# Optimization experiments

Hardware: AMD Instinct MI355X
Metric: run time of the kernel (lower is better)

Reference implementation:

```python
"""Hybrid bidirectional encoder trunk: 4 interleaved residual layers.

Layer i uses token mixer (i mod 3) alone, then a dense SwiGLU channel mixer;
every sub-layer is pre-RMSNorm with a residual add.
  mixer 0 (A): short gated convolution  y = W_out(B * conv3(C * h)),  [B|C|h] = W_in x
  mixer 1 (B): 2-D neighbourhood attention on a (ROWS x 64) token grid,
               window min(8,ROWS) x 16 clamped at borders, QK-norm, per-head
               learned 2-D relative-position bias
  mixer 2 (C): Hyena order-2 gated long convolution with implicit, two-sided
               (bidirectional) filters of length L applied via rfft/irfft at 2L
Input  x: (BATCH, SEQ, D_MODEL) float32
Output  : (BATCH, SEQ, D_MODEL)
"""
import math
import jax, jax.numpy as jnp
from jax import lax
import numpy as np

D_MODEL = 1024
BATCH = 16
SEQ = 2048
DEPTH = 4

N_MIXERS = 3
N_A_LAYERS = (DEPTH + 2) // 3
N_B_LAYERS = (DEPTH + 1) // 3
N_C_LAYERS = DEPTH // 3

RMS_EPS = 1e-6
CONV_W = 3

NA_HEAD_DIM = 64
NA_HEADS = D_MODEL // NA_HEAD_DIM
GRID_W = 64
NA_MAX_ROWS = 8
NA_COLS = 16
NA_QCOLS = 16
NA_SPAN = NA_QCOLS + NA_COLS

HYENA_ORDER = 2
HYENA_BANDS = 16
HYENA_EMB = 1 + 2 * HYENA_BANDS
HYENA_FILTER_HIDDEN = 64
HYENA_DECAY_TARGET = 1e-2
HYENA_FAST_DECAY = 0.3
HYENA_SLOW_DECAY = 1.5

FFN_HIDDEN = ((8 * D_MODEL + 3 * 256 - 1) // (3 * 256)) * 256


def rmsnorm(x, g):
    xf = x.astype(jnp.float32)
    y = xf * lax.rsqrt(jnp.mean(xf * xf, axis=-1, keepdims=True) + RMS_EPS)
    return (y * g.astype(jnp.float32)).astype(x.dtype)


def depthwise_conv3(x, w, b=None):
    c = x.shape[-1]
    y = lax.conv_general_dilated(
        x, w.astype(x.dtype)[:, None, :], (1,), ((CONV_W // 2, CONV_W // 2),),
        dimension_numbers=('NWC', 'WIO', 'NWC'), feature_group_count=c)
    return y if b is None else y + b.astype(x.dtype)


def short_conv_mixer(h, w_in, conv_w, w_out):
    b_gate, c_gate, u = jnp.split(h @ w_in, 3, axis=-1)
    return (b_gate * depthwise_conv3(c_gate * u, conv_w)) @ w_out


def na_column_tables():
    cb = np.arange(GRID_W // NA_QCOLS)
    starts = np.clip(cb * NA_QCOLS - NA_COLS // 2, 0, GRID_W - NA_SPAN)
    key_col = starts[:, None] + np.arange(NA_SPAN)
    q_col = cb[:, None] * NA_QCOLS + np.arange(NA_QCOLS)
    col_start = np.clip(q_col - NA_COLS // 2, 0, GRID_W - NA_COLS)
    kc = key_col[:, None, :]
    valid = (kc >= col_start[:, :, None]) & (kc < col_start[:, :, None] + NA_COLS)
    dc_idx = np.clip(kc - q_col[:, :, None] + NA_COLS - 1, 0, 2 * NA_COLS - 2)
    return key_col, valid, dc_idx


def neighborhood_attention(h, w_qkv, q_g, k_g, rpb, w_out):
    bsz, seq, d = h.shape
    rows = seq // GRID_W
    wr = min(NA_MAX_ROWS, rows)
    q, k, v = jnp.split(h @ w_qkv, 3, axis=-1)
    grid = (bsz, rows, GRID_W, NA_HEADS, NA_HEAD_DIM)
    q = rmsnorm(q.reshape(grid), q_g)
    k = rmsnorm(k.reshape(grid), k_g)
    v = v.reshape(grid)
    key_col, valid, dc_idx = na_column_tables()
    ncb = key_col.shape[0]
    scale = NA_HEAD_DIM ** -0.5
    neg = jnp.finfo(jnp.float32).min
    mask = valid[None, None, :, :, None, :]

    def row_block(r):
        rs = jnp.clip(r - wr // 2, 0, rows - wr)
        q_r = lax.dynamic_index_in_dim(q, r, axis=1, keepdims=False)
        q_r = q_r.reshape(bsz, ncb, NA_QCOLS, NA_HEADS, NA_HEAD_DIM)
        k_r = lax.dynamic_slice_in_dim(k, rs, wr, axis=1)[:, :, key_col]
        v_r = lax.dynamic_slice_in_dim(v, rs, wr, axis=1)[:, :, key_col]
        s = jnp.einsum('bnqhd,brnkhd->bhnqrk', q_r, k_r).astype(jnp.float32) * scale
        dr_idx = rs + jnp.arange(wr) - r + NA_MAX_ROWS - 1
        bias = rpb[:, dr_idx[None, None, :, None], dc_idx[:, :, None, :]]
        s = jnp.where(mask, s + bias.astype(jnp.float32)[None], neg)
        p = jax.nn.softmax(s.reshape(s.shape[:4] + (wr * NA_SPAN,)), axis=-1)
        p = p.reshape(s.shape).astype(v.dtype)
        o = jnp.einsum('bhnqrk,brnkhd->bnqhd', p, v_r)
        return o.reshape(bsz, GRID_W, d)

    o = lax.map(row_block, jnp.arange(rows))
    return o.transpose(1, 0, 2, 3).reshape(bsz, seq, d) @ w_out


def hyena_filters(seq, w1, b1, w2, b2, w3, freq):
    f32 = jnp.float32
    t = jnp.linspace(0.0, 1.0, seq, dtype=f32)[:, None]
    bands = jnp.linspace(1e-4, HYENA_BANDS - 1, HYENA_BANDS, dtype=f32)
    ang = (2.0 * math.pi) * jnp.arange(seq, dtype=f32)[:, None] / seq * bands
    z = jnp.concatenate([t, jnp.cos(ang), -jnp.sin(ang)], axis=-1)
    fr = freq.astype(f32)
    hid = jnp.sin(fr * (z @ w1.astype(f32) + b1.astype(f32)))
    hid = jnp.sin(fr * (hid @ w2.astype(f32) + b2.astype(f32)))
    filt = (hid @ w3.astype(f32)).reshape(seq, HYENA_ORDER, 2, D_MODEL)
    lt = math.log(HYENA_DECAY_TARGET)
    deltas = jnp.abs(jnp.linspace(lt / HYENA_SLOW_DECAY, lt / HYENA_FAST_DECAY, D_MODEL, dtype=f32))
    filt = filt * jnp.exp(-t * deltas)[:, None, None, :]
    fwd, rev = filt[:, :, 0], filt[:, :, 1]
    h_full = jnp.concatenate([fwd[:1] + rev[:1], fwd[1:], jnp.zeros_like(fwd[:1]), rev[:0:-1]], axis=0)
    h_full = h_full / jnp.sum(jnp.abs(h_full), axis=0, keepdims=True)
    return jnp.fft.rfft(h_full, axis=0)


def hyena_mixer(h, w_in, short_w, short_b, f_w1, f_b1, f_w2, f_b2, f_w3, f_freq, f_skip, w_out):
    seq = h.shape[1]
    v, x1, x2 = jnp.split(depthwise_conv3(h @ w_in, short_w, short_b), 3, axis=-1)
    h_freq = hyena_filters(seq, f_w1, f_b1, f_w2, f_b2, f_w3, f_freq)

    def long_conv(u, n):
        uf = u.astype(jnp.float32)
        y = jnp.fft.irfft(jnp.fft.rfft(uf, n=2 * seq, axis=1) * h_freq[:, n], n=2 * seq, axis=1)[:, :seq]
        return (y + uf * f_skip[n].astype(jnp.float32)).astype(u.dtype)

    z = x1 * long_conv(v, 0)
    z = x2 * long_conv(z, 1)
    return z @ w_out


def swiglu(h, w13, w2):
    g, u = jnp.split(h @ w13, 2, axis=-1)
    return (jax.nn.silu(g) * u) @ w2


def setup_inputs(seed: int = 0) -> dict:
    key = jax.random.key(seed)
    ks = jax.random.split(key, 24)
    f32 = jnp.float32

    def nrm(k, shape, fan_in):
        return jax.random.normal(k, shape, f32) * (fan_in ** -0.5)

    def gain(k, shape):
        return 1.0 + 0.02 * jax.random.normal(k, shape, f32)

    def small(k, shape, s=0.02):
        return s * jax.random.normal(k, shape, f32)

    D = D_MODEL
    return {
        'x': jax.random.normal(ks[0], (BATCH, SEQ, D), f32),
        'norm_mix_g': gain(ks[1], (DEPTH, D)),
        'norm_ffn_g': gain(ks[2], (DEPTH, D)),
        'a_w_in': nrm(ks[3], (N_A_LAYERS, D, 3 * D), D),
        'a_conv_w': nrm(ks[4], (N_A_LAYERS, CONV_W, D), CONV_W),
        'a_w_out': nrm(ks[5], (N_A_LAYERS, D, D), D),
        'b_w_qkv': nrm(ks[6], (N_B_LAYERS, D, 3 * D), D),
        'b_q_norm_g': gain(ks[7], (N_B_LAYERS, NA_HEAD_DIM)),
        'b_k_norm_g': gain(ks[8], (N_B_LAYERS, NA_HEAD_DIM)),
        'b_rpb': small(ks[9], (N_B_LAYERS, NA_HEADS, 2 * NA_MAX_ROWS - 1, 2 * NA_COLS - 1)),
        'b_w_out': nrm(ks[10], (N_B_LAYERS, D, D), D),
        'c_w_in': nrm(ks[11], (N_C_LAYERS, D, 3 * D), D),
        'c_short_w': nrm(ks[12], (N_C_LAYERS, CONV_W, 3 * D), CONV_W),
        'c_short_b': small(ks[13], (N_C_LAYERS, 3 * D)),
        'c_f_w1': nrm(ks[14], (N_C_LAYERS, HYENA_EMB, HYENA_FILTER_HIDDEN), HYENA_EMB),
        'c_f_b1': small(ks[15], (N_C_LAYERS, HYENA_FILTER_HIDDEN)),
        'c_f_w2': nrm(ks[16], (N_C_LAYERS, HYENA_FILTER_HIDDEN, HYENA_FILTER_HIDDEN), HYENA_FILTER_HIDDEN),
        'c_f_b2': small(ks[17], (N_C_LAYERS, HYENA_FILTER_HIDDEN)),
        'c_f_w3': nrm(ks[18], (N_C_LAYERS, HYENA_FILTER_HIDDEN, HYENA_ORDER * 2 * D), HYENA_FILTER_HIDDEN),
        'c_f_freq': gain(ks[19], (N_C_LAYERS, HYENA_FILTER_HIDDEN)),
        'c_f_skip': small(ks[20], (N_C_LAYERS, HYENA_ORDER, D), 0.5),
        'c_w_out': nrm(ks[21], (N_C_LAYERS, D, D), D),
        'f_w13': nrm(ks[22], (DEPTH, D, 2 * FFN_HIDDEN), D),
        'f_w2': nrm(ks[23], (DEPTH, FFN_HIDDEN, D), FFN_HIDDEN),
    }


def reference(x, norm_mix_g, norm_ffn_g, a_w_in, a_conv_w, a_w_out,
              b_w_qkv, b_q_norm_g, b_k_norm_g, b_rpb, b_w_out,
              c_w_in, c_short_w, c_short_b, c_f_w1, c_f_b1, c_f_w2, c_f_b2,
              c_f_w3, c_f_freq, c_f_skip, c_w_out, f_w13, f_w2):
    ia = ib = ic = 0
    for i in range(DEPTH):
        h = rmsnorm(x, norm_mix_g[i])
        kind = i % N_MIXERS
        if kind == 0:
            y = short_conv_mixer(h, a_w_in[ia], a_conv_w[ia], a_w_out[ia])
            ia += 1
        elif kind == 1:
            y = neighborhood_attention(h, b_w_qkv[ib], b_q_norm_g[ib], b_k_norm_g[ib], b_rpb[ib], b_w_out[ib])
            ib += 1
        else:
            y = hyena_mixer(h, c_w_in[ic], c_short_w[ic], c_short_b[ic], c_f_w1[ic], c_f_b1[ic],
                            c_f_w2[ic], c_f_b2[ic], c_f_w3[ic], c_f_freq[ic], c_f_skip[ic], c_w_out[ic])
            ic += 1
        x = x + y
        x = x + swiglu(rmsnorm(x, norm_ffn_g[i]), f_w13[i], f_w2[i])
    return x
```

## Files before the change

### kernel.hip

```cpp
#include <hip/hip_runtime.h>
#include <hip/hip_cooperative_groups.h>
#include <cstdio>
#include <cstdint>
namespace cg = cooperative_groups;
namespace pg8 {
#define PG8_LAS __attribute__((address_space(3)))
typedef unsigned short bf16_t;
typedef short bf16x8 __attribute__((ext_vector_type(8)));
typedef float f32x4 __attribute__((ext_vector_type(4)));
typedef unsigned u32x4 __attribute__((ext_vector_type(4)));
constexpr int BM = 256, BK = 64, HALF = 128, HTB = HALF * BK * 2  , STAGE_BYTES = 8 * HTB, NXCD = 8, WGM = 8;

__host__ __device__ __forceinline__ int lds_byte(int r, int c) { const int st = (r >> 4) * 2 + (c >> 5), rr = r & 15, cc = c & 31, ob = rr * 64 + cc * 2; return st * 1024 + (ob ^ (((ob >> 9) & 1) << 5)); }
__host__ __device__ __forceinline__ void stage_rc(int b, int& R, int& C) { const int st = b / 1024, sb = b % 1024, swz = sb ^ (((sb >> 9) & 1) << 5); R = (st >> 1) * 16 + swz / 64; C = (st & 1) * 32 + (swz % 64) / 2; }
__host__ __device__ __forceinline__ int perm32(int rho) { const int n = rho >> 4, i = rho & 15; return 8 * (i >> 2) + 4 * n + (i & 3); }

struct Unit { int pm, pn, idx; };
struct Gemm { const bf16_t* A; const bf16_t* Bt; int M, N, K; };

struct StaticOrder {
    int nM, nN, nwg, G, c;
    __host__ __device__ void init(int M, int N, int G_, int c_) { nM = M / BM; nN = N / BM; nwg = nM * nN; G = G_; c = c_; }
    __host__ __device__ bool next(int i, Unit& u) const {
        const long L = (long)i * G + c; if (L >= nwg) return false;
// ... 272 lines not shown
    nloc = mine > 0u ? mine : 1u; nx = cnt > 0u ? cnt : 1u;
}

__device__ __forceinline__ void xcd_barrier(const XcdBarrier& b) {
    asm volatile("s_waitcnt vmcnt(0)" ::: "memory");
    __syncthreads();
    if (threadIdx.x == 0) {
        unsigned* bar = b.bar;
        __builtin_amdgcn_s_waitcnt(0);
        unsigned nloc = b.st[0], nx = b.st[1];
        if (nloc == 0u) { xcd_barrier_complete(bar, b.x, nloc, nx); b.st[0] = nloc; b.st[1] = nx; }
        const unsigned old = xb_add(&bar[XB_XSUB(b.x)], 1u);
        const unsigned gen = old / nloc;
        if (old + 1u == (gen + 1u) * nloc) {
            __builtin_amdgcn_fence(__ATOMIC_RELEASE, "agent");
            asm volatile("s_waitcnt vmcnt(0)" ::: "memory");
            const unsigned og = xb_add(&bar[XB_TOP], 1u);
            const unsigned tg = og / nx;
            if (og + 1u == (tg + 1u) * nx) xb_add(&bar[XB_TOPGEN], 1u);
            else XB_SPIN(xb_ld(&bar[XB_TOPGEN]) == tg, bar);
            __builtin_amdgcn_fence(__ATOMIC_ACQUIRE, "agent");
            xb_add(&bar[XB_XGEN(b.x)], 1u);
            asm volatile("s_waitcnt vmcnt(0)" ::: "memory");
        } else {
            XB_SPIN(xb_ld(&bar[XB_XGEN(b.x)]) == gen, bar);
            __builtin_amdgcn_fence(__ATOMIC_ACQUIRE, "agent");
            asm volatile("s_waitcnt vmcnt(0)" ::: "memory");
        }
    }
    __syncthreads();
}

__device__ __forceinline__ void transpose_item(const float* __restrict__ W, int K, int N, const float* __restrict__ gain, bf16* WT, int dst_row0, LAS float* scr, int k0, int n0, int lane) {
    float tv[32];
#pragma unroll
    for (int i = 0; i < 32; ++i) { const int kk = 2 * i + (lane >> 5); tv[i] = W[(size_t)(k0 + kk) * N + n0 + (lane & 31)]; }
#pragma unroll
    for (int i = 0; i < 32; ++i) { const int kk = 2 * i + (lane >> 5); float v = tv[i]; if (gain) v *= gain[k0 + kk]; scr[kk * 33 + (lane & 31)] = v; }
    LDS_WAIT();
    const int c = lane & 7;
#pragma unroll
    for (int j = 0; j < 4; ++j) { const int n = (lane >> 3) + 8 * j; const LAS float* s = scr + (8 * c) * 33 + n;
        v4u o; o.x = pk2(s[0 * 33], s[1 * 33]); o.y = pk2(s[2 * 33], s[3 * 33]); o.z = pk2(s[4 * 33], s[5 * 33]); o.w = pk2(s[6 * 33], s[7 * 33]);
        *(v4u*)(WT + (size_t)(dst_row0 + n) * K + k0 + 8 * c) = o; }
    LDS_WAIT();
}

struct Args { const float* in[24]; float* out; unsigned char* ws; int ph_lo, ph_hi; };

__device__ __forceinline__ void phase_prologue(const Args& a, LAS unsigned char* lds, int gw, int ngw, int wave, int lane) {
    LAS float* scr = (LAS float*)(lds + wave * 16384);
    constexpr int I_IN = 16 * 96, I_OUT = 16 * 32, I_13 = 16 * 176, I_2 = 44 * 32, I_L = I_IN + I_OUT + I_13 + I_2;
    for (int it = gw; it < NLAYER * I_L; it += ngw) {
        const int L = it / I_L; int r = it - L * I_L;
        const float* win = (L == 1) ? a.in[6] : (L == 2) ? a.in[11] : (L == 0 ? a.in[3] : a.in[3] + (size_t)DM * NQKV);
        const float* wout = (L == 1) ? a.in[10] : (L == 2) ? a.in[21] : (L == 0 ? a.in[5] : a.in[5] + (size_t)DM * DM);
        bf16* wl = (bf16*)(a.ws + WS_W + (size_t)L * W_LAYER);
        if (r < I_IN) { const int kb = r / 96, nb = r % 96; transpose_item(win, DM, NQKV, a.in[1] + L * DM, wl + W_IN / 2, 32 * nb, scr, 64 * kb, 32 * nb, lane); continue; }
        r -= I_IN;
        if (r < I_OUT) { const int kb = r / 32, nb = r % 32; transpose_item(wout, DM, DM, nullptr, wl + W_OUT / 2, 32 * nb, scr, 64 * kb, 32 * nb, lane); continue; }
        r -= I_OUT;
        if (r < I_13) { const int kb = r / 176, nb = r % 176, n0 = 32 * nb, half = n0 / FFH, j = n0 % FFH, dst = 256 * (j / 128) + 128 * half + (j % 128);
            transpose_item(a.in[22] + (size_t)L * DM * NW13, DM, NW13, a.in[2] + L * DM, wl + W_13 / 2, dst, scr, 64 * kb, n0, lane); continue; }
        r -= I_13;
        { const int kb = r / 32, nb = r % 32; transpose_item(a.in[23] + (size_t)L * FFH * DM, FFH, DM, nullptr, wl + W_2 / 2, 32 * nb, scr, 64 * kb, 32 * nb, lane); }
    }
    const float* w1 = a.in[14]; const float* b1 = a.in[15]; const float* w2 = a.in[16]; const float* b2 = a.in[17]; const float* fr = a.in[19];
    float* hid = (float*)(a.ws + WS_HID);
    for (int t = gw; t < SEQ; t += ngw) {
        float zv = 0.f;
        if (lane == 0) zv = (float)t / (float)(SEQ - 1);
        else if (lane <= 32) { const int k = (lane - 1) & 15; const float band = 1e-4f + (float)k * ((15.0f - 1e-4f) / 15.0f);
            const float ang = ((6.283185307179586f * (float)t) / (float)SEQ) * band; zv = (lane <= 16) ? cosf(ang) : -sinf(ang); }
        float a1 = b1[lane];
        for (int e = 0; e < 33; ++e) a1 += __shfl(zv, e) * w1[e * 64 + lane];
        const float f = fr[lane];
        const float h1 = sinf(f * a1);
        float a2 = b2[lane];
        for (int i = 0; i < 64; ++i) a2 += __shfl(h1, i) * w2[i * 64 + lane];
        hid[t * 64 + lane] = sinf(f * a2);
    }
}

__device__ __forceinline__ void phase_filters(const Args& a, int gw, int ngw, int lane) {
    const float* hid = (const float*)(a.ws + WS_HID); const float* w3 = a.in[18]; bf16* KF = (bf16*)(a.ws + WS_KF);
    for (int p = gw; p < 2 * DM; p += ngw) {
        const int o = p >> 10, d = p & 1023, cf = o * 2048 + d, cr = cf + 1024;
        const float delta = 4.605170185988091f * (1.0f / 1.5f + (float)d * ((1.0f / 0.3f - 1.0f / 1.5f) / 1023.0f));
        float inv = 0.f;
        bf16* kf = KF + (size_t)p * KF_LEN;
        float wf[64], wr[64];
#pragma unroll
        for (int j = 0; j < 64; ++j) { wf[j] = w3[(size_t)j * 4096 + cf]; wr[j] = w3[(size_t)j * 4096 + cr]; }
#pragma unroll 1
        for (int pass = 0; pass < 2; ++pass) {
            float asum = 0.f;
#pragma unroll 1
            for (int it = 0; it < 32; ++it) {
                const int t = lane + 64 * it; const f32x4* hr = (const f32x4*)(hid + t * 64);
                float af = 0.f, ar = 0.f;
#pragma unroll
                for (int j4 = 0; j4 < 16; ++j4) { const f32x4 h = hr[j4];
                    af += h[0] * wf[4 * j4] + h[1] * wf[4 * j4 + 1] + h[2] * wf[4 * j4 + 2] + h[3] * wf[4 * j4 + 3];
                    ar += h[0] * wr[4 * j4] + h[1] * wr[4 * j4 + 1] + h[2] * wr[4 * j4 + 2] + h[3] * wr[4 * j4 + 3]; }
                const float dec = __expf(-((float)t / (float)(SEQ - 1)) * delta);
                af *= dec; ar *= dec;
                if (pass == 0) asum += (t == 0) ? fabsf(af + ar) : (fabsf(af) + fabsf(ar));
                else { if (t == 0) kf[2048] = f2bf((af + ar) * inv); else { kf[2048 - t] = f2bf(af * inv); kf[2048 + t] = f2bf(ar * inv); } }
            }
            if (pass == 0) inv = 1.0f / wave_sum(asum);
        }
        if (lane < 17) kf[lane == 0 ? 0 : 4095 + lane] = 0;
    }
}

__device__ __forceinline__ void phase_norm0(const float* __restrict__ x, bf16* __restrict__ xn, float* __restrict__ ss, int gw, int ngw, int lane) {
    for (int m = gw; m < MTOK; m += ngw) {
        const f32x4* xr = (const f32x4*)(x + (size_t)m * DM) + lane;
        f32x4 v[4]; float s = 0.f;
#pragma unroll
        for (int j = 0; j < 4; ++j) { v[j] = xr[64 * j]; s += (v[j].x * v[j].x + v[j].y * v[j].y) + (v[j].z * v[j].z + v[j].w * v[j].w); }
        s = wave_sum(s);
        if (lane < 16) ss[(size_t)m * 16 + lane] = (lane == 0) ? s : 0.f;
        unsigned long long* o8 = (unsigned long long*)(xn + (size_t)m * DM) + lane;
#pragma unroll
        for (int j = 0; j < 4; ++j) o8[64 * j] = (unsigned long long)pk2(v[j].x, v[j].y) | ((unsigned long long)pk2(v[j].z, v[j].w) << 32);
    }
}

__device__ __forceinline__ void fill_row_scales(const pg8::StaticOrder& S, const float* ss, LAS float* rst, int tid) {
    for (int idx = tid; idx < 11 * 256; idx += NTHREADS) { pg8::Unit u; if (!S.next(idx >> 8, u)) break; rst[idx] = pg8::row_rscale(ss, u.pm * 256 + (idx & 255)); }
    __syncthreads();
}

__device__ __forceinline__ void phase_shortconv(const bf16* __restrict__ big, const float* __restrict__ cw, bf16* __restrict__ outp, int gtid, int ngt) {
    for (int idx = gtid; idx < MTOK * 128; idx += ngt) {
        const int m = idx >> 7, d0 = (idx & 127) * 8, t = m & (SEQ - 1);
        const bf16* row = big + (size_t)m * NQKV + d0;
        const v4u bv = *(const v4u*)row, c1 = *(const v4u*)(row + DM), u1 = *(const v4u*)(row + 2 * DM);
        v4u c0 = {0u, 0u, 0u, 0u}, u0 = c0, c2 = c0, u2 = c0;
        if (t > 0) { c0 = *(const v4u*)(row - NQKV + DM); u0 = *(const v4u*)(row - NQKV + 2 * DM); }
        if (t < SEQ - 1) { c2 = *(const v4u*)(row + NQKV + DM); u2 = *(const v4u*)(row + NQKV + 2 * DM); }
        const f32x4 wa0 = *(const f32x4*)(cw + d0), wa1 = *(const f32x4*)(cw + d0 + 4), wb0 = *(const f32x4*)(cw + DM + d0), wb1 = *(const f32x4*)(cw + DM + d0 + 4),
                    wc0 = *(const f32x4*)(cw + 2 * DM + d0), wc1 = *(const f32x4*)(cw + 2 * DM + d0 + 4);
        v4u o;
#pragma unroll
        for (int k = 0; k < 4; ++k) {
            const float w0l = (k < 2) ? wa0[2 * k] : wa1[2 * k - 4], w0h = (k < 2) ? wa0[2 * k + 1] : wa1[2 * k - 3];
            const float w1l = (k < 2) ? wb0[2 * k] : wb1[2 * k - 4], w1h = (k < 2) ? wb0[2 * k + 1] : wb1[2 * k - 3];
            const float w2l = (k < 2) ? wc0[2 * k] : wc1[2 * k - 4], w2h = (k < 2) ? wc0[2 * k + 1] : wc1[2 * k - 3];
            const float lo = bflo(bv[k]) * (w0l * (bflo(c0[k]) * bflo(u0[k])) + w1l * (bflo(c1[k]) * bflo(u1[k])) + w2l * (bflo(c2[k]) * bflo(u2[k])));
            const float hi = bfhi(bv[k]) * (w0h * (bfhi(c0[k]) * bfhi(u0[k])) + w1h * (bfhi(c1[k]) * bfhi(u1[k])) + w2h * (bfhi(c2[k]) * bfhi(u2[k])));
            o[k] = pk2(lo, hi);
        }
        *(v4u*)(outp + (size_t)m * DM + d0) = o;
    }
}

__device__ __forceinline__ void norm_frag(const v4u r0, const v4u r1, const LAS float* g, int quad, float extra, bf16x8& f0, bf16x8& f1) {
    float x[16];
#pragma unroll
    for (int k = 0; k < 4; ++k) { x[2 * k] = bflo(r0[k]); x[2 * k + 1] = bfhi(r0[k]); x[8 + 2 * k] = bflo(r1[k]); x[9 + 2 * k] = bfhi(r1[k]); }
    float ss = 0.f;
#pragma unroll
    for (int k = 0; k < 16; ++k) ss += x[k] * x[k];
    ss += __shfl_xor(ss, 16); ss += __shfl_xor(ss, 32);
    const float r = rsqrtf(ss * (1.0f / 64.0f) + RMS_EPS) * extra;
    v4u o0, o1;
#pragma unroll
    for (int k = 0; k < 4; ++k) { o0[k] = pk2c(x[2 * k] * r * g[8 * quad + 2 * k], x[2 * k + 1] * r * g[8 * quad + 2 * k + 1]);
        o1[k] = pk2c(x[8 + 2 * k] * r * g[32 + 8 * quad + 2 * k], x[9 + 2 * k] * r * g[32 + 8 * quad + 2 * k + 1]); }
    f0 = __builtin_bit_cast(bf16x8, o0); f1 = __builtin_bit_cast(bf16x8, o1);
}

constexpr int AR_SLOT = 16640, AR_V = 8192, AR_RK = 16384, AR_NSLOT = 9, AR_RPB = AR_NSLOT * AR_SLOT, AR_G = AR_RPB + 1920;
__device__ __forceinline__ int ar_off(int k, int c) { return k * 128 + ((c ^ (k & 7)) << 4); }

constexpr int A3_NSLOT = 8, A3_RPB = A3_NSLOT * AR_SLOT, A3_G = A3_RPB + 1920, A3_CMB = A3_G + 256, A3_CMB_BYTES = 4608;
static_assert(A3_CMB + 4 * A3_CMB_BYTES <= MISC_OFF, "attention LDS map");
__device__ __forceinline__ void phase_natten3(const bf16* qkv, const float* qg, const float* kg, const float* rpb, const float* kss, bf16* outp, LAS unsigned char* lds, int vcu, int G, int wave, int lane, int tid) {
    LAS float* rpb_l = (LAS float*)(lds + A3_RPB); LAS float* g_l = (LAS float*)(lds + A3_G);
    const int n = lane & 15, quad = lane >> 4, qq = (lane >> 2) & 3, p = lane & 3;
    const int cb = wave & 3, kh = wave >> 2;
    LAS unsigned char* cmb = lds + A3_CMB + cb * A3_CMB_BYTES;
    const int lk = (tid >> 3) & 63, lc = tid & 7;
    for (int unit = vcu; unit < NB * 16; unit += G) {
        const int b = unit >> 4, h = unit & 15;
        const bf16* kvbase = qkv + (size_t)b * SEQ * NQKV + DM + h * 64 + lc * 8 + (size_t)lk * NQKV;
        const float* ksbase = kss + (size_t)(2 * h) * MTOK + (size_t)b * SEQ + tid;
        __syncthreads();
        for (int i = tid; i < 15 * 31; i += NTHREADS) rpb_l[i] = rpb[h * (15 * 31) + i];
        if (tid < 64) g_l[tid] = qg[tid] * kg[tid];
        {   v4u rk_[8], rv_[8]; float rs_[8];
#pragma unroll
            for (int rho = 0; rho < 8; ++rho) { const bf16* pp = kvbase + (size_t)rho * 64 * NQKV; rk_[rho] = *(const v4u*)pp; rv_[rho] = *(const v4u*)(pp + DM);
                rs_[rho] = (tid < 64) ? ksbase[rho * 64] + ksbase[MTOK + rho * 64] : 0.f; }
// ... 175 lines not shown
#pragma unroll
        for (int k = 0; k < 8; ++k) { const int c = tid + 512 * k; *(LAS v4u*)(lds + (c >> 8) * U_STRIDE + 16 * (c & 255)) = ur[k]; }
        hyena_put_filter(lds, f0, tid);
        const HyFilt f1 = hyena_fetch_filter(KF + (size_t)(DM + d) * KF_LEN, tid);
        v2u xx[16];
#pragma unroll
        for (int ti = 0; ti < 16; ++ti) xx[ti] = *(const v2u*)(X1T + ((size_t)d * NB + n) * SEQ + 256 * wave + 16 * ti + 4 * quad);
        f32x4 acc[16];
        hyena_conv(lds, acc, toep0, uaddr0);
        const float sk0 = skip[d], sk1 = skip[DM + d];
        v2u z[16];
#pragma unroll
        for (int ti = 0; ti < 16; ++ti) { const int t = 256 * wave + 16 * ti + 4 * quad;
            const v2u vv = *(const LAS v2u*)(lds + n * U_STRIDE + 2 * t);
            const float z0 = bflo(xx[ti].x) * (acc[ti][0] + sk0 * bflo(vv.x)), z1 = bfhi(xx[ti].x) * (acc[ti][1] + sk0 * bfhi(vv.x));
            const float z2 = bflo(xx[ti].y) * (acc[ti][2] + sk0 * bflo(vv.y)), z3 = bfhi(xx[ti].y) * (acc[ti][3] + sk0 * bfhi(vv.y));
            z[ti].x = pk2(z0, z1); z[ti].y = pk2(z2, z3); }
        __syncthreads();
#pragma unroll
        for (int ti = 0; ti < 16; ++ti) { const int t = 256 * wave + 16 * ti + 4 * quad; *(LAS v2u*)(lds + n * U_STRIDE + 2 * t) = z[ti]; }
        hyena_put_filter(lds, f1, tid);
        if (d + G < DM) { const v4u* src = (const v4u*)(VT + (size_t)(d + G) * NB * SEQ);
#pragma unroll
            for (int k = 0; k < 8; ++k) ur[k] = src[tid + 512 * k];
            f0 = hyena_fetch_filter(KF + (size_t)(d + G) * KF_LEN, tid); }
        hyena_conv(lds, acc, toep0, uaddr0);
        __syncthreads();
#pragma unroll
        for (int ti = 0; ti < 16; ++ti) { const int t = 256 * wave + 16 * ti + 4 * quad;
            const float o0 = acc[ti][0] + sk1 * bflo(z[ti].x), o1 = acc[ti][1] + sk1 * bfhi(z[ti].x), o2 = acc[ti][2] + sk1 * bflo(z[ti].y), o3 = acc[ti][3] + sk1 * bfhi(z[ti].y);
            v2u w; w.x = pk2(o0, o1); w.y = pk2(o2, o3); *(LAS v2u*)(lds + n * U_STRIDE + 2 * t) = w; }
        __syncthreads();
        {   v4u* dst = (v4u*)vrow;
#pragma unroll
            for (int k = 0; k < 8; ++k) { const int c = tid + 512 * k; dst[c] = *(const LAS v4u*)(lds + (c >> 8) * U_STRIDE + 16 * (c & 255)); } }
        __syncthreads();
    }
}
constexpr int C5_STRIDE = 132;
__device__ __forceinline__ void phase_hyena_post(const bf16* big, const float* sw, const float* sb, const bf16* ZT, bf16* outp, LAS unsigned char* lds, int gw, int ngw, int wave, int lane) {
    LAS unsigned char* scr = lds + wave * 16384;
    for (int id = gw; id < 512 * 16; id += ngw) {
        const int dtile = id & 15, tt = id >> 4, b = tt >> 5, t0 = (tt & 31) * 64, d0 = dtile * 64;
        const int cg = 2 * DM + d0 + lane; const float w0 = sw[cg], w1 = sw[NQKV + cg], w2 = sw[2 * NQKV + cg], bias = sb[cg];
        const bf16* pp = big + (size_t)(b * SEQ + t0) * NQKV + cg;
        unsigned short pr[66];
#pragma unroll
        for (int k = 0; k < 66; ++k) { const int t = t0 - 1 + k; pr[k] = (t >= 0 && t < SEQ) ? pp[(long)(k - 1) * NQKV] : (unsigned short)0; }
        v4u zv[8];
#pragma unroll
        for (int ps = 0; ps < 8; ++ps) { const int dd = ps * 8 + (lane >> 3), part = lane & 7; zv[ps] = *(const v4u*)(ZT + ((size_t)(d0 + dd) * NB + b) * SEQ + t0 + part * 8); }
#pragma unroll
        for (int ps = 0; ps < 8; ++ps) { const int dd = ps * 8 + (lane >> 3), part = lane & 7;
            LAS unsigned* w = (LAS unsigned*)(scr + dd * C5_STRIDE + part * 16); w[0] = zv[ps].x; w[1] = zv[ps].y; w[2] = zv[ps].z; w[3] = zv[ps].w; }
        LDS_WAIT();
        const LAS unsigned short* zr = (const LAS unsigned short*)(scr + lane * C5_STRIDE);
        bf16* op = outp + (size_t)(b * SEQ + t0) * DM + d0 + lane;
#pragma unroll
        for (int k = 0; k < 64; ++k) { const float y = (w0 * bf2f(pr[k]) + w1 * bf2f(pr[k + 1]) + w2 * bf2f(pr[k + 2]) + bias) * bf2f(zr[k]); op[(size_t)k * DM] = f2bf(y); }
        LDS_WAIT();
    }
}

__global__ void __launch_bounds__(NTHREADS, 2) mk_fwd(Args a) {
    extern __shared__ __attribute__((aligned(16))) unsigned char lds_raw[];
    LAS unsigned char* lds = (LAS unsigned char*)lds_raw;
    cg::grid_group grid = cg::this_grid();
    const int tid = threadIdx.x, lane = tid & 63, wave = __builtin_amdgcn_readfirstlane(tid >> 6);
    const int G = gridDim.x, bx = blockIdx.x;
    const int vcu = (G % 8 == 0) ? (bx % 8) * (G / 8) + bx / 8 : bx;
    const int gw = vcu * NWAVES + wave, ngw = G * NWAVES;
    unsigned char* ws = a.ws;
    float* SS = (float*)(ws + WS_SS); bf16* XN = (bf16*)(ws + WS_XN); bf16* VT = (bf16*)(ws + WS_VT); bf16* MIXO = (bf16*)(ws + WS_MIXO); bf16* BIG = (bf16*)(ws + WS_BIG);
    const int lo = a.ph_lo, hi = a.ph_hi; int ph = 0;
    volatile LAS unsigned* MISC = (volatile LAS unsigned*)(lds + MISC_OFF);
    if (tid < 16) MISC[tid] = 0u;
    __syncthreads();
    XcdBarrier xbar = xcd_barrier_post((unsigned*)(ws + WS_BAR), MISC);
#define PH_BEGIN if (ph >= lo && ph < hi) {
#define PH_END   if (ph + 1 < hi) { if (ph == 0) grid.sync(); else xcd_barrier(xbar); } } ++ph;

    PH_BEGIN phase_prologue(a, lds, gw, ngw, wave, lane);
    PH_END
    PH_BEGIN phase_filters(a, gw, ngw, lane); phase_norm0(a.in[0], XN, SS, gw, ngw, lane); PH_END

    { constexpr int L = 0;

        constexpr int kind = L % 3;
        const bf16* wl = (const bf16*)(ws + WS_W + (size_t)L * W_LAYER);
        PH_BEGIN { pg8::Gemm g{XN, wl + W_IN / 2, MTOK, NQKV, DM}; pg8::StaticOrder S; S.init(MTOK, NQKV, G, bx); pg8::EpiBf16PT<(kind == 1)> E{BIG, NQKV, (const LAS float*)(lds + RST_OFF), (float*)(ws + WS_KSS), MTOK}; fill_row_scales(S, SS, (LAS float*)(lds + RST_OFF), tid);
                   pg8::gemm_phase<pg8::EpiBf16PT<(kind == 1)>, pg8::StaticOrder, true, true>(lds, g, S, E);
 } PH_END
        if (kind == 0) {
            PH_BEGIN phase_shortconv(BIG, a.in[4] + (size_t)(L / 3) * 3 * DM, MIXO, vcu * NTHREADS + tid, G * NTHREADS);
            PH_END
        } else if (kind == 1) {
            PH_BEGIN
            phase_natten3(BIG, a.in[7], a.in[8], a.in[9], (const float*)(ws + WS_KSS), MIXO, lds, vcu, G, wave, lane, tid); PH_END
        } else {
            PH_BEGIN phase_hyena_pre(BIG, a.in[12], a.in[13], VT, MIXO, lds, gw, ngw, wave, lane);
            PH_END
            PH_BEGIN
            phase_hyena(VT, MIXO, (const bf16*)(ws + WS_KF), a.in[20], lds, vcu, G, wave, lane, tid); PH_END
            PH_BEGIN phase_hyena_post(BIG, a.in[12], a.in[13], VT, MIXO, lds, gw, ngw, wave, lane);
            PH_END
        }
        PH_BEGIN { pg8::Gemm g{MIXO, wl + W_OUT / 2, MTOK, DM, DM}; pg8::StaticOrder S; S.init(MTOK, DM, G, bx); pg8::EpiResNorm E{a.out, XN, SS, DM};
                   pg8::gemm_phase<pg8::EpiResNorm, pg8::StaticOrder, true, true>(lds, g, S, E); } PH_END
        PH_BEGIN { pg8::Gemm g{XN, wl + W_13 / 2, MTOK, NW13, DM}; pg8::StaticOrder S; S.init(MTOK, NW13, G, bx); pg8::EpiSwiGLU E{BIG, FFH, (const LAS float*)(lds + RST_OFF)}; fill_row_scales(S, SS, (LAS float*)(lds + RST_OFF), tid);
                   pg8::gemm_phase<pg8::EpiSwiGLU, pg8::StaticOrder, true, true>(lds, g, S, E);
 } PH_END
        PH_BEGIN { pg8::Gemm g{BIG, wl + W_2 / 2, MTOK, DM, FFH}; pg8::StaticOrder S; S.init(MTOK, DM, G, bx); pg8::EpiResNormT<(L == NLAYER - 1)> E{a.out, XN, SS, DM};
                   pg8::gemm_phase<pg8::EpiResNormT<(L == NLAYER - 1)>, pg8::StaticOrder, true, true>(lds, g, S, E); } PH_END
        }
    { constexpr int L = 1;

        constexpr int kind = L % 3;
        const bf16* wl = (const bf16*)(ws + WS_W + (size_t)L * W_LAYER);
        PH_BEGIN { pg8::Gemm g{XN, wl + W_IN / 2, MTOK, NQKV, DM}; pg8::StaticOrder S; S.init(MTOK, NQKV, G, bx); pg8::EpiBf16PT<(kind == 1)> E{BIG, NQKV, (const LAS float*)(lds + RST_OFF), (float*)(ws + WS_KSS), MTOK}; fill_row_scales(S, SS, (LAS float*)(lds + RST_OFF), tid);
                   pg8::gemm_phase<pg8::EpiBf16PT<(kind == 1)>, pg8::StaticOrder, true, true>(lds, g, S, E);
 } PH_END
        if (kind == 0) {
            PH_BEGIN phase_shortconv(BIG, a.in[4] + (size_t)(L / 3) * 3 * DM, MIXO, vcu * NTHREADS + tid, G * NTHREADS);
            PH_END
        } else if (kind == 1) {
            PH_BEGIN
            phase_natten3(BIG, a.in[7], a.in[8], a.in[9], (const float*)(ws + WS_KSS), MIXO, lds, vcu, G, wave, lane, tid); PH_END
        } else {
            PH_BEGIN phase_hyena_pre(BIG, a.in[12], a.in[13], VT, MIXO, lds, gw, ngw, wave, lane);
            PH_END
            PH_BEGIN
            phase_hyena(VT, MIXO, (const bf16*)(ws + WS_KF), a.in[20], lds, vcu, G, wave, lane, tid); PH_END
            PH_BEGIN phase_hyena_post(BIG, a.in[12], a.in[13], VT, MIXO, lds, gw, ngw, wave, lane);
            PH_END
        }
        PH_BEGIN { pg8::Gemm g{MIXO, wl + W_OUT / 2, MTOK, DM, DM}; pg8::StaticOrder S; S.init(MTOK, DM, G, bx); pg8::EpiResNorm E{a.out, XN, SS, DM};
                   pg8::gemm_phase<pg8::EpiResNorm, pg8::StaticOrder, true, true>(lds, g, S, E); } PH_END
        PH_BEGIN { pg8::Gemm g{XN, wl + W_13 / 2, MTOK, NW13, DM}; pg8::StaticOrder S; S.init(MTOK, NW13, G, bx); pg8::EpiSwiGLU E{BIG, FFH, (const LAS float*)(lds + RST_OFF)}; fill_row_scales(S, SS, (LAS float*)(lds + RST_OFF), tid);
                   pg8::gemm_phase<pg8::EpiSwiGLU, pg8::StaticOrder, true, true>(lds, g, S, E);
 } PH_END
        PH_BEGIN { pg8::Gemm g{BIG, wl + W_2 / 2, MTOK, DM, FFH}; pg8::StaticOrder S; S.init(MTOK, DM, G, bx); pg8::EpiResNormT<(L == NLAYER - 1)> E{a.out, XN, SS, DM};
                   pg8::gemm_phase<pg8::EpiResNormT<(L == NLAYER - 1)>, pg8::StaticOrder, true, true>(lds, g, S, E); } PH_END
        }
    { constexpr int L = 2;

        constexpr int kind = L % 3;
        const bf16* wl = (const bf16*)(ws + WS_W + (size_t)L * W_LAYER);
        PH_BEGIN { pg8::Gemm g{XN, wl + W_IN / 2, MTOK, NQKV, DM}; pg8::StaticOrder S; S.init(MTOK, NQKV, G, bx); pg8::EpiBf16PT<(kind == 1)> E{BIG, NQKV, (const LAS float*)(lds + RST_OFF), (float*)(ws + WS_KSS), MTOK}; fill_row_scales(S, SS, (LAS float*)(lds + RST_OFF), tid);
                   pg8::gemm_phase<pg8::EpiBf16PT<(kind == 1)>, pg8::StaticOrder, true, true>(lds, g, S, E);
 } PH_END
        if (kind == 0) {
            PH_BEGIN phase_shortconv(BIG, a.in[4] + (size_t)(L / 3) * 3 * DM, MIXO, vcu * NTHREADS + tid, G * NTHREADS);
            PH_END
        } else if (kind == 1) {
            PH_BEGIN
            phase_natten3(BIG, a.in[7], a.in[8], a.in[9], (const float*)(ws + WS_KSS), MIXO, lds, vcu, G, wave, lane, tid); PH_END
        } else {
            PH_BEGIN phase_hyena_pre(BIG, a.in[12], a.in[13], VT, MIXO, lds, gw, ngw, wave, lane);
            PH_END
            PH_BEGIN
            phase_hyena(VT, MIXO, (const bf16*)(ws + WS_KF), a.in[20], lds, vcu, G, wave, lane, tid); PH_END
            PH_BEGIN phase_hyena_post(BIG, a.in[12], a.in[13], VT, MIXO, lds, gw, ngw, wave, lane);
            PH_END
        }
        PH_BEGIN { pg8::Gemm g{MIXO, wl + W_OUT / 2, MTOK, DM, DM}; pg8::StaticOrder S; S.init(MTOK, DM, G, bx); pg8::EpiResNorm E{a.out, XN, SS, DM};
                   pg8::gemm_phase<pg8::EpiResNorm, pg8::StaticOrder, true, true>(lds, g, S, E); } PH_END
        PH_BEGIN { pg8::Gemm g{XN, wl + W_13 / 2, MTOK, NW13, DM}; pg8::StaticOrder S; S.init(MTOK, NW13, G, bx); pg8::EpiSwiGLU E{BIG, FFH, (const LAS float*)(lds + RST_OFF)}; fill_row_scales(S, SS, (LAS float*)(lds + RST_OFF), tid);
// ... 69 lines not shown
```

Baseline: 4.031 ms.

## Stage Hyena filter hidden tiles in LDS and compute filters in one pass

```diff
diff --git a/kernel.hip b/kernel.hip
--- a/kernel.hip
+++ b/kernel.hip
@@ -378,36 +378,46 @@
     }
 }
 
-__device__ __forceinline__ void phase_filters(const Args& a, int gw, int ngw, int lane) {
+__device__ __forceinline__ void phase_filters(const Args& a, LAS unsigned char* lds, int vcu, int G, int wave, int lane, int tid) {
     const float* hid = (const float*)(a.ws + WS_HID); const float* w3 = a.in[18]; bf16* KF = (bf16*)(a.ws + WS_KF);
-    for (int p = gw; p < 2 * DM; p += ngw) {
-        const int o = p >> 10, d = p & 1023, cf = o * 2048 + d, cr = cf + 1024;
+    constexpr int HS = 272;
+    for (int p0 = vcu * NWAVES; p0 < 2 * DM; p0 += G * NWAVES) {
+        const int p = p0 + wave, o = p >> 10, d = p & 1023, cf = o * 2048 + d, cr = cf + 1024;
         const float delta = 4.605170185988091f * (1.0f / 1.5f + (float)d * ((1.0f / 0.3f - 1.0f / 1.5f) / 1023.0f));
-        float inv = 0.f;
         bf16* kf = KF + (size_t)p * KF_LEN;
-        float wf[64], wr[64];
-#pragma unroll
-        for (int j = 0; j < 64; ++j) { wf[j] = w3[(size_t)j * 4096 + cf]; wr[j] = w3[(size_t)j * 4096 + cr]; }
+        LAS float* wcol = (LAS float*)(lds + 17408 + NWAVES * 16384 + wave * 512);
+        wcol[lane] = w3[(size_t)lane * 4096 + cf]; wcol[64 + lane] = w3[(size_t)lane * 4096 + cr];
+        float asum = 0.f;
+        LAS float* vals = (LAS float*)(lds + 17408 + wave * 16384);
+        v4u hreg[2];
+#pragma unroll
+        for (int i = 0; i < 2; ++i) { const int idx = tid + 512 * i; hreg[i] = *(const v4u*)(hid + (size_t)(idx >> 4) * 64 + (idx & 15) * 4); }
 #pragma unroll 1
-        for (int pass = 0; pass < 2; ++pass) {
-            float asum = 0.f;
-#pragma unroll 1
-            for (int it = 0; it < 32; ++it) {
-                const int t = lane + 64 * it; const f32x4* hr = (const f32x4*)(hid + t * 64);
-                float af = 0.f, ar = 0.f;
-#pragma unroll
-                for (int j4 = 0; j4 < 16; ++j4) { const f32x4 h = hr[j4];
-                    af += h[0] * wf[4 * j4] + h[1] * wf[4 * j4 + 1] + h[2] * wf[4 * j4 + 2] + h[3] * wf[4 * j4 + 3];
-                    ar += h[0] * wr[4 * j4] + h[1] * wr[4 * j4 + 1] + h[2] * wr[4 * j4 + 2] + h[3] * wr[4 * j4 + 3]; }
-                const float dec = __expf(-((float)t / (float)(SEQ - 1)) * delta);
-                af *= dec; ar *= dec;
-                if (pass == 0) asum += (t == 0) ? fabsf(af + ar) : (fabsf(af) + fabsf(ar));
-                else { if (t == 0) kf[2048] = f2bf((af + ar) * inv); else { kf[2048 - t] = f2bf(af * inv); kf[2048 + t] = f2bf(ar * inv); } }
-            }
-            if (pass == 0) inv = 1.0f / wave_sum(asum);
-        }
+        for (int tb = 0; tb < 32; ++tb) {
+            __syncthreads();
+#pragma unroll
+            for (int i = 0; i < 2; ++i) { const int idx = tid + 512 * i; *(LAS v4u*)(lds + (idx >> 4) * HS + (idx & 15) * 16) = hreg[i]; }
+            if (tb < 31) {
+#pragma unroll
+                for (int i = 0; i < 2; ++i) { const int idx = tid + 512 * i; hreg[i] = *(const v4u*)(hid + (size_t)((tb + 1) * 64 + (idx >> 4)) * 64 + (idx & 15) * 4); } }
+            __syncthreads();
+            const int t = tb * 64 + lane; const LAS f32x4* hr = (const LAS f32x4*)(lds + lane * HS);
+            float af = 0.f, ar = 0.f;
+#pragma unroll
+            for (int j4 = 0; j4 < 16; ++j4) { const f32x4 h = hr[j4]; const f32x4 a4 = ((const LAS f32x4*)wcol)[j4], b4 = ((const LAS f32x4*)wcol)[16 + j4];
+                af += h[0] * a4[0] + h[1] * a4[1] + h[2] * a4[2] + h[3] * a4[3];
+                ar += h[0] * b4[0] + h[1] * b4[1] + h[2] * b4[2] + h[3] * b4[3]; }
+            const float dec = __expf(-((float)t / (float)(SEQ - 1)) * delta);
+            af *= dec; ar *= dec; vals[(2 * tb) * 64 + lane] = af; vals[(2 * tb + 1) * 64 + lane] = ar;
+            asum += (t == 0) ? fabsf(af + ar) : (fabsf(af) + fabsf(ar));
+        }
+        const float inv = 1.0f / wave_sum(asum);
+#pragma unroll 4
+        for (int tb = 0; tb < 32; ++tb) { const int t = tb * 64 + lane; const float vf = vals[(2 * tb) * 64 + lane], vr = vals[(2 * tb + 1) * 64 + lane];
+            if (t == 0) kf[2048] = f2bf((vf + vr) * inv); else { kf[2048 - t] = f2bf(vf * inv); kf[2048 + t] = f2bf(vr * inv); } }
         if (lane < 17) kf[lane == 0 ? 0 : 4095 + lane] = 0;
     }
+    __syncthreads();
 }
 
 __device__ __forceinline__ void phase_norm0(const float* __restrict__ x, bf16* __restrict__ xn, float* __restrict__ ss, int gw, int ngw, int lane) {
@@ -749,7 +759,7 @@
 
     PH_BEGIN phase_prologue(a, lds, gw, ngw, wave, lane);
     PH_END
-    PH_BEGIN phase_filters(a, gw, ngw, lane); phase_norm0(a.in[0], XN, SS, gw, ngw, lane); PH_END
+    PH_BEGIN phase_filters(a, lds, vcu, G, wave, lane, tid); phase_norm0(a.in[0], XN, SS, gw, ngw, lane); PH_END
 
     { constexpr int L = 0;
 
```

Result: faster. 3.847 ms (-4.6%).
